# Optimization experiments

Measured on AMD Instinct MI355X. Metric: run time of the kernel, lower is better.

The kernel has to match this reference:

```python
import math
import jax, jax.numpy as jnp
from jax import lax
import numpy as np

D_MODEL = 1024
BATCH = 8
SEQ = 4096
DEPTH = 2

GROUP_WIDTH = D_MODEL // 4
D_MIX = 4 * GROUP_WIDTH
EPS = 1e-6

GLA_HEADS = 4
GLA_DK = GROUP_WIDTH // (2 * GLA_HEADS)
GLA_DV = GROUP_WIDTH // GLA_HEADS
GLA_GATE_RANK = 16
GLA_GATE_NORM = 16.0
GLA_CHUNK = 64

DIFF_HEADS = 4
DIFF_DH = GROUP_WIDTH // (2 * DIFF_HEADS)
DIFF_DV = 2 * DIFF_DH
DIFF_BLOCK = 128
ROPE_THETA = 10000.0

S5_CH = 16
S5_GROUPS = GROUP_WIDTH // S5_CH
S5_STATE = 64

LRU_WIDTH = GROUP_WIDTH
LRU_BLOCKS = 4
LRU_BLOCK = LRU_WIDTH // LRU_BLOCKS
LRU_CONV = 4
LRU_C = 8.0

D_FF = 4 * D_MODEL

SPLITS = (GLA_HEADS * GLA_DK, GLA_HEADS * GLA_DK, GLA_HEADS * GLA_DV, GLA_GATE_RANK, GLA_HEADS * GLA_DV,
          DIFF_HEADS * 2 * DIFF_DH, DIFF_HEADS * 2 * DIFF_DH, DIFF_HEADS * DIFF_DV,
          GROUP_WIDTH,
          LRU_WIDTH, LRU_WIDTH)
D_IN = sum(SPLITS)


def _rmsnorm(x, g):
    xf = x.astype(jnp.float32)
    y = xf * lax.rsqrt(jnp.mean(xf * xf, axis=-1, keepdims=True) + EPS) * g.astype(jnp.float32)
    return y.astype(x.dtype)


def _split_cols(p):
    offs = [int(o) for o in np.cumsum(SPLITS)[:-1]]
    return jnp.split(p, offs, axis=-1)


def _lin_combine(e1, e2):
    a1, b1 = e1
    a2, b2 = e2
    return (a2 * a1, a2 * b1 + b2)


def _gla(q, k, v, glr, og, w_gate, b_gate, norm_g):
    f32 = jnp.float32
    B, S, _ = q.shape
    H, DK, DV, C = GLA_HEADS, GLA_DK, GLA_DV, GLA_CHUNK
    NC = S // C

    def chunks(t, d):
        return t.astype(f32).reshape(B, NC, C, H, d).transpose(0, 3, 1, 2, 4)

    qc = chunks(q, DK) * (DK ** -0.5)
    kc = chunks(k, DK)
    vc = chunks(v, DV)
    g = jax.nn.log_sigmoid(glr.astype(f32) @ w_gate.astype(f32) + b_gate.astype(f32)) / GLA_GATE_NORM
    gc = g.reshape(B, NC, C, H, DK).transpose(0, 3, 1, 2, 4)
    bcum = jnp.cumsum(gc, axis=3)
    blast = bcum[:, :, :, -1:, :]
    q_dec = qc * jnp.exp(bcum)
    k_dec = kc * jnp.exp(-bcum)
    k_st = kc * jnp.exp(blast - bcum)
    mask = jnp.tril(jnp.ones((C, C), dtype=bool))
    attn = jnp.where(mask, jnp.einsum('bhncd,bhnjd->bhncj', q_dec, k_dec), 0.0)
    o = jnp.einsum('bhncj,bhnjv->bhncv', attn, vc)
    kv = jnp.einsum('bhncd,bhncv->bhndv', k_st, vc)
    dec = jnp.exp(blast[:, :, :, 0, :])

    def step(state, inp):
        d, kvn = inp
        return d[..., None] * state + kvn, state

    _, s_prev = lax.scan(step, jnp.zeros((B, H, DK, DV), f32),
                         (jnp.moveaxis(dec, 2, 0), jnp.moveaxis(kv, 2, 0)))
    s_prev = jnp.moveaxis(s_prev, 0, 2)
    o = o + jnp.einsum('bhncd,bhndv->bhncv', q_dec, s_prev)
    o = o.transpose(0, 2, 3, 1, 4).reshape(B, S, H, DV)
    o = _rmsnorm(o, norm_g) * jax.nn.silu(og.astype(f32).reshape(B, S, H, DV))
    return o.reshape(B, S, H * DV)


def _rope_tables(S, dh):
    inv = ROPE_THETA ** (-jnp.arange(0, dh, 2, dtype=jnp.float32) / dh)
    ang = jnp.arange(S, dtype=jnp.float32)[:, None] * inv[None, :]
    emb = jnp.concatenate([ang, ang], axis=-1)
    return jnp.cos(emb), jnp.sin(emb)


def _rope(x, cos, sin):
    c = cos[None, :, None, None, :].astype(x.dtype)
    s = sin[None, :, None, None, :].astype(x.dtype)
    x1, x2 = jnp.split(x, 2, axis=-1)
    return x * c + jnp.concatenate([-x2, x1], axis=-1) * s


def _diff_attn(q, k, v, lq1, lk1, lq2, lk2, norm_g, lam_init):
    f32 = jnp.float32
    B, S, _ = q.shape
    H, DH, DV, BLK = DIFF_HEADS, DIFF_DH, DIFF_DV, DIFF_BLOCK
    NB = S // BLK
    cos, sin = _rope_tables(S, DH)
    q = _rope(q.reshape(B, S, H, 2, DH), cos, sin) * (DH ** -0.5)
    k = _rope(k.reshape(B, S, H, 2, DH), cos, sin)
    v = v.reshape(B, S, H, DV)
    lam = (jnp.exp(jnp.sum(lq1.astype(f32) * lk1.astype(f32)))
           - jnp.exp(jnp.sum(lq2.astype(f32) * lk2.astype(f32))) + lam_init)
    qb = q.reshape(B, NB, BLK, H, 2, DH).transpose(1, 0, 2, 3, 4, 5)
    kpos = jnp.arange(S)

    def block(args):
        q_blk, i = args
        s = jnp.einsum('bqhcd,bkhcd->bhcqk', q_blk, k).astype(f32)
        qpos = i * BLK + jnp.arange(BLK)
        mask = kpos[None, :] <= qpos[:, None]
        p = jax.nn.softmax(jnp.where(mask, s, -jnp.inf), axis=-1)
        w = p[:, :, 0] - lam * p[:, :, 1]
        return jnp.einsum('bhqk,bkhv->bqhv', w.astype(v.dtype), v)

    o = lax.map(block, (qb, jnp.arange(NB)))
    o = o.transpose(1, 0, 2, 3, 4).reshape(B, S, H, DV)
    o = _rmsnorm(o, norm_g) * (1.0 - lam_init)
    return o.reshape(B, S, H * DV)


def _s5(u, log_step, a_re, a_im, b_re, b_im, c_re, c_im, d, w_glu, b_glu):
    f32 = jnp.float32
    B, S, W = u.shape
    G, P, CH = S5_GROUPS, S5_STATE, S5_CH
    uf = u.astype(f32)
    ug = uf.reshape(B, S, G, CH)
    step = jnp.exp(log_step.astype(f32))[:, None]
    lr, li = a_re.astype(f32), a_im.astype(f32)
    mag = jnp.exp(lr * step)
    ab_re = mag * jnp.cos(li * step)
    ab_im = mag * jnp.sin(li * step)
    den = lr * lr + li * li
    nr, ni = ab_re - 1.0, ab_im
    cr = (nr * lr + ni * li) / den
    ci = (ni * lr - nr * li) / den
    br, bi = b_re.astype(f32), b_im.astype(f32)
    bb_re = cr[..., None] * br - ci[..., None] * bi
    bb_im = cr[..., None] * bi + ci[..., None] * br
    bu_re = jnp.einsum('bsgh,gph->bsgp', ug, bb_re)
    bu_im = jnp.einsum('bsgh,gph->bsgp', ug, bb_im)
    ar = jnp.broadcast_to(ab_re[None, None], (1, S, G, P))
    ai = jnp.broadcast_to(ab_im[None, None], (1, S, G, P))

    def combine(e1, e2):
        a1r, a1i, b1r, b1i = e1
        a2r, a2i, b2r, b2i = e2
        return (a2r * a1r - a2i * a1i, a2r * a1i + a2i * a1r,
                a2r * b1r - a2i * b1i + b2r, a2r * b1i + a2i * b1r + b2i)

    _, _, xr, xi = lax.associative_scan(combine, (ar, ai, bu_re, bu_im), axis=1)
    y = (jnp.einsum('gqp,bsgp->bsgq', c_re.astype(f32), xr)
         - jnp.einsum('gqp,bsgp->bsgq', c_im.astype(f32), xi))
    y = y.reshape(B, S, W) + d.astype(f32) * uf
    y = jax.nn.gelu(y)
    return y * jax.nn.sigmoid(y @ w_glu.astype(f32) + b_glu.astype(f32))


def _rglru(xb, gate, conv_w, conv_b, w_a, b_a, w_x, b_x, lam):
    f32 = jnp.float32
    B, S, W = xb.shape
    xc = lax.conv_general_dilated(xb.astype(f32), conv_w.astype(f32)[:, None, :],
                                  window_strides=(1,), padding=[(LRU_CONV - 1, 0)],
                                  dimension_numbers=('NWC', 'WIO', 'NWC'),
                                  feature_group_count=W) + conv_b.astype(f32)
    xr = xc.reshape(B, S, LRU_BLOCKS, LRU_BLOCK)
    r = jax.nn.sigmoid(jnp.einsum('bsnc,ncd->bsnd', xr, w_a.astype(f32)).reshape(B, S, W) + b_a.astype(f32))
    i = jax.nn.sigmoid(jnp.einsum('bsnc,ncd->bsnd', xr, w_x.astype(f32)).reshape(B, S, W) + b_x.astype(f32))
    log_a = -LRU_C * r * jax.nn.softplus(-lam.astype(f32))
    a = jnp.exp(log_a)
    mult = jnp.sqrt(jnp.maximum(-jnp.expm1(2.0 * log_a), 1e-12))
    _, h = lax.associative_scan(_lin_combine, (a, mult * (i * xc)), axis=1)
    return h * jax.nn.gelu(gate.astype(f32))


def setup_inputs(seed: int = 0) -> dict:
    key = jax.random.key(seed)
    ks = iter(jax.random.split(key, 48))
    f32 = jnp.float32
    L = DEPTH

    def nrm(shape, scale):
        return jax.random.normal(next(ks), shape, f32) * scale

    def gain(shape):
        return 1.0 + 0.01 * jax.random.normal(next(ks), shape, f32)

    x = nrm((BATCH, SEQ, D_MODEL), 1.0)
    ln_mix_pre = gain((L, D_MODEL))
    ln_mix_post = gain((L, D_MODEL))
    ln_ffn_pre = gain((L, D_MODEL))
    ln_ffn_post = gain((L, D_MODEL))
    w_in = nrm((L, D_MODEL, D_IN), D_MODEL ** -0.5)
    w_out = nrm((L, D_MIX, D_MODEL), D_MIX ** -0.5)
    gla_w_gate = nrm((L, GLA_GATE_RANK, GLA_HEADS * GLA_DK), GLA_GATE_RANK ** -0.5)
    gla_b_gate = nrm((L, GLA_HEADS * GLA_DK), 0.01)
    gla_norm = gain((L, GLA_DV))
    diff_lq1 = nrm((L, DIFF_DH), 0.1)
    diff_lk1 = nrm((L, DIFF_DH), 0.1)
    diff_lq2 = nrm((L, DIFF_DH), 0.1)
    diff_lk2 = nrm((L, DIFF_DH), 0.1)
    diff_norm = gain((L, DIFF_DV))
    s5_log_step = jax.random.uniform(next(ks), (L, S5_GROUPS), f32,
                                     minval=math.log(1e-3), maxval=math.log(1e-1))
    s5_a_re = -0.5 + nrm((L, S5_GROUPS, S5_STATE), 0.01)
    s5_a_im = math.pi * jnp.arange(S5_STATE, dtype=f32)[None, None, :] + nrm((L, S5_GROUPS, S5_STATE), 0.01)
    s5_b_re = nrm((L, S5_GROUPS, S5_STATE, S5_CH), (2 * S5_CH) ** -0.5)
    s5_b_im = nrm((L, S5_GROUPS, S5_STATE, S5_CH), (2 * S5_CH) ** -0.5)
    s5_c_re = nrm((L, S5_GROUPS, S5_CH, S5_STATE), (2 * S5_STATE) ** -0.5)
    s5_c_im = nrm((L, S5_GROUPS, S5_CH, S5_STATE), (2 * S5_STATE) ** -0.5)
    s5_d = nrm((L, GROUP_WIDTH), 1.0)
    s5_w_glu = nrm((L, GROUP_WIDTH, GROUP_WIDTH), GROUP_WIDTH ** -0.5)
    s5_b_glu = nrm((L, GROUP_WIDTH), 0.01)
    lru_conv_w = nrm((L, LRU_CONV, LRU_WIDTH), LRU_CONV ** -0.5)
    lru_conv_b = nrm((L, LRU_WIDTH), 0.01)
    lru_w_a = nrm((L, LRU_BLOCKS, LRU_BLOCK, LRU_BLOCK), LRU_BLOCK ** -0.5)
    lru_b_a = nrm((L, LRU_WIDTH), 0.01)
    lru_w_x = nrm((L, LRU_BLOCKS, LRU_BLOCK, LRU_BLOCK), LRU_BLOCK ** -0.5)
    lru_b_x = nrm((L, LRU_WIDTH), 0.01)
    a_pow = jax.random.uniform(next(ks), (L, LRU_WIDTH), f32, minval=0.9, maxval=0.999)
    a0 = a_pow ** (1.0 / LRU_C)
    lru_lambda = jnp.log(a0) - jnp.log1p(-a0)
    ffn_w1 = nrm((L, D_MODEL, D_FF), D_MODEL ** -0.5)
    ffn_w2 = nrm((L, D_FF, D_MODEL), D_FF ** -0.5)
    return {"x": x, "ln_mix_pre": ln_mix_pre, "ln_mix_post": ln_mix_post,
            "ln_ffn_pre": ln_ffn_pre, "ln_ffn_post": ln_ffn_post,
            "w_in": w_in, "w_out": w_out,
            "gla_w_gate": gla_w_gate, "gla_b_gate": gla_b_gate, "gla_norm": gla_norm,
            "diff_lq1": diff_lq1, "diff_lk1": diff_lk1, "diff_lq2": diff_lq2, "diff_lk2": diff_lk2,
            "diff_norm": diff_norm,
# ... rest of the reference not shown
```

## Files before the change

kernel.hip:

```cpp
#include <hip/hip_runtime.h>
#include <hip/hip_cooperative_groups.h>
#include <cstdio>
#include <cstdint>
namespace cg = cooperative_groups;
namespace pg8 {
#define PG8_LAS __attribute__((address_space(3)))
typedef unsigned short bf16_t;
typedef short bf16x8 __attribute__((ext_vector_type(8)));
typedef float f32x4 __attribute__((ext_vector_type(4)));
typedef unsigned u32x4 __attribute__((ext_vector_type(4)));
constexpr int BM = 256, BK = 64, HALF = 128, HTB = HALF * BK * 2  , STAGE_BYTES = 8 * HTB, NXCD = 8, WGM = 8;

__host__ __device__ __forceinline__ int lds_byte(int r, int c) { const int st = (r >> 4) * 2 + (c >> 5), rr = r & 15, cc = c & 31, ob = rr * 64 + cc * 2; return st * 1024 + (ob ^ (((ob >> 9) & 1) << 5)); }
__host__ __device__ __forceinline__ void stage_rc(int b, int& R, int& C) { const int st = b / 1024, sb = b % 1024, swz = sb ^ (((sb >> 9) & 1) << 5); R = (st >> 1) * 16 + swz / 64; C = (st & 1) * 32 + (swz % 64) / 2; }
__host__ __device__ __forceinline__ int perm32(int rho) { const int n = rho >> 4, i = rho & 15; return 8 * (i >> 2) + 4 * n + (i & 3); }

struct Unit { int pm, pn; };
struct Gemm { const bf16_t* A; const bf16_t* Bt; int M, N, K; };

struct StaticOrder {
    int nM, nN, nwg, G, c;
    __host__ __device__ void init(int M, int N, int G_, int c_) { nM = M / BM; nN = N / BM; nwg = nM * nN; G = G_; c = c_; }
    __host__ __device__ bool next(int i, Unit& u) const {
        const long L = (long)i * G + c; if (L >= nwg) return false;
        int wgid = (int)L; { const int q = nwg / NXCD, r = nwg % NXCD, xcd = wgid % NXCD, off = wgid / NXCD; wgid = (xcd < r ? xcd * (q + 1) : r * (q + 1) + (xcd - r) * q) + off; }
        const int nig = WGM * nN, gid = wgid / nig, fm = gid * WGM, gsz = (nM - fm) < WGM ? (nM - fm) : WGM;
        u.pm = fm + ((wgid % nig) % gsz); u.pn = (wgid % nig) / gsz; return true;
    }
    __device__ __forceinline__ void a_ready(const Unit&) const {}
    __device__ __forceinline__ void done(const Unit&) const {}
};

__device__ __forceinline__ unsigned cvt_pk_bf16(float lo, float hi) { unsigned r; asm volatile("v_cvt_pk_bf16_f32 %0, %1, %2" : "=v"(r) : "v"(lo), "v"(hi)); return r; }
template <int ACT> struct EpiBf16 {
    static constexpr bool PERM = true, AFTER_DRAIN = false;
    bf16_t* O; int ldc;
    __device__ __forceinline__ void operator()(const f32x4 (&acc)[2][2][4][2], const Unit& u, int wr, int wc, int fr, int fq) const {
        const int row0 = u.pm * BM + wr * 64 + fr; const int col0 = u.pn * BM + wc * 32 + 8 * fq;
#pragma unroll
        for (int ai = 0; ai < 2; ++ai)
#pragma unroll
            for (int m = 0; m < 4; ++m) { bf16_t* rowp = O + (size_t)(row0 + ai * HALF + m * 16) * ldc + col0;
#pragma unroll
                for (int bj = 0; bj < 2; ++bj) { f32x4 v0 = acc[ai][bj][m][0], v1 = acc[ai][bj][m][1];
                    if (ACT == 2) {
#pragma unroll
                        for (int e = 0; e < 4; ++e) { float a = v0[e] > 0.f ? v0[e] : 0.f; v0[e] = a * a; float b = v1[e] > 0.f ? v1[e] : 0.f; v1[e] = b * b; } }
                    u32x4 w; w.x = cvt_pk_bf16(v0[0], v0[1]); w.y = cvt_pk_bf16(v0[2], v0[3]); w.z = cvt_pk_bf16(v1[0], v1[1]); w.w = cvt_pk_bf16(v1[2], v1[3]);
                    *(u32x4*)(rowp + bj * HALF) = w; } }
    }
    __device__ __forceinline__ void fused(f32x4 (&)[2][2][4][2], const Unit&, int, int, int, int, PG8_LAS unsigned char*, int, int) const {}
};
struct EpiGlu {
    static constexpr bool PERM = true, AFTER_DRAIN = false;
    const bf16_t* Y_; const float* bias_; bf16_t* O; int ldo, coff;
    __device__ __forceinline__ void operator()(const f32x4 (&acc)[2][2][4][2], const Unit& u, int wr, int wc, int fr, int fq) const {
        const int row0 = u.pm * BM + wr * 64 + fr; const int col0 = u.pn * BM + wc * 32 + 8 * fq;
// ... 354 lines not shown
  #undef START
  #undef RESC
  #undef ROT
}
constexpr int ATTN_LDS_BYTES=LDS_BYTES;
struct AttnTensors { const bf16* Q; const bf16* K; const bf16* V; bf16* O; };
struct AttnUnit { int bh; int qb; };
struct StaticOrder {
  int vcu,G;
  __device__ __forceinline__ explicit StaticOrder(int grid,int block):vcu((grid%8==0)?(block%8)*(grid/8)+block/8:block),G(grid){}
  __device__ __forceinline__ bool next(int i,AttnUnit&u)const{
    if(G==256){ if(i>=4)return false; const int s=vcu&3; u.bh=vcu>>2; u.qb=(i==0)?s:(i==1)?7-s:(i==2)?8+s:15-s; return true; }
    const int L=i*G+vcu; if(L>=BATCH*NHEAD*NQB)return false; u.bh=L/NQB; u.qb=NQB-1-(L%NQB); return true; }
  __device__ __forceinline__ void a_ready(const AttnUnit&)const{}
  __device__ __forceinline__ void done(const AttnUnit&)const{}
};
template<class Sched,int THRL=8> __device__ __forceinline__ void attn_phase(char*lds,const AttnTensors&T,const Sched&S){
  AttnUnit u;
  for(int i=0;S.next(i,u);++i){ S.a_ready(u); attn_unit<THRL>(u.bh/NHEAD,u.bh%NHEAD,u.qb,T.Q,T.K,T.V,T.O,lds); S.done(u); }
}
#undef SBAR
#undef WAIT_BAR
}
#define LAS __attribute__((address_space(3)))
typedef unsigned short bf16;
typedef float f32x4 __attribute__((ext_vector_type(4)));
typedef unsigned u32x4 __attribute__((ext_vector_type(4)));
typedef unsigned u32x2 __attribute__((ext_vector_type(2)));
constexpr int NB = 8, SEQ = 4096, T = NB * SEQ, DM = 1024, DFF = 4096, PP = 2560, NLAYER = 2, NWAVES = 8;
constexpr float EPS = 1e-6f;
constexpr int C_GQ = 0, C_GK = 128, C_GV = 256, C_GOG = 512, C_DQ = 768, C_DK = 1024, C_DV = 1280, C_SU = 1536, C_RX = 1792, C_RG = 2048, C_GLR = 2304;
__host__ __device__ __forceinline__ int win_src_col(int c) { return c < 512 ? c : (c < 2304 ? c + 16 : (c < 2320 ? 512 + (c - 2304) : -1)); }
constexpr size_t MiB = 1u << 20;
constexpr size_t WS_ROPE = 1 * MiB;
constexpr size_t WS_S5E = 2 * MiB;
constexpr size_t WS_LRUP = 3 * MiB;
constexpr size_t WS_LRUE = WS_LRUP + 512 * 1024;
constexpr size_t WS_GDEC = 4 * MiB;
constexpr size_t WS_WGLU = 5 * MiB;
constexpr size_t WS_WIN = 8 * MiB;
constexpr size_t WS_WOUT = 18 * MiB;
constexpr size_t WS_W1 = 22 * MiB;
constexpr size_t WS_W2 = 38 * MiB;
constexpr size_t WS_XF = 56 * MiB;
constexpr size_t WS_MIXO = 120 * MiB;
constexpr size_t WS_YS5 = 184 * MiB;
constexpr size_t WS_GLAS = 200 * MiB;
constexpr size_t WS_PROJ = 216 * MiB;
constexpr size_t WS_QP = 376 * MiB;
constexpr size_t WS_KP = 408 * MiB;
constexpr size_t WS_LH = 440 * MiB;
constexpr size_t WS_CP = 456 * MiB;
constexpr size_t WS_HID = 216 * MiB;
constexpr size_t WS_END = 472 * MiB;
constexpr int WLDS = 18432;
constexpr int LDS_BYTES = NWAVES * WLDS;
static_assert(LDS_BYTES >= pg8::STAGE_BYTES && LDS_BYTES >= attn_body::ATTN_LDS_BYTES, "lds");

__device__ __forceinline__ float bf2f(unsigned short b) { return __uint_as_float((unsigned)b << 16); }
__device__ __forceinline__ unsigned pk2(float lo, float hi) { return pg8::cvt_pk_bf16(lo, hi); }
__device__ __forceinline__ void unpack8(const u32x4 v, float* f) {
    f[0] = __uint_as_float(v.x << 16); f[1] = __uint_as_float(v.x & 0xffff0000u); f[2] = __uint_as_float(v.y << 16); f[3] = __uint_as_float(v.y & 0xffff0000u);
    f[4] = __uint_as_float(v.z << 16); f[5] = __uint_as_float(v.z & 0xffff0000u); f[6] = __uint_as_float(v.w << 16); f[7] = __uint_as_float(v.w & 0xffff0000u); }
__device__ __forceinline__ u32x4 pack8(const float* f) { u32x4 w; w.x = pk2(f[0], f[1]); w.y = pk2(f[2], f[3]); w.z = pk2(f[4], f[5]); w.w = pk2(f[6], f[7]); return w; }
__device__ __forceinline__ float sigmoidf_(float z) { return 1.f / (1.f + __expf(-z)); }
__device__ __forceinline__ float gelu_tanh(float x) { return x / (1.f + __expf(-1.5957691216057308f * (x + 0.044715f * x * x * x))); }
__device__ __forceinline__ float wave_sum(float v) {
#pragma unroll
    for (int o = 1; o < 64; o <<= 1) v += __shfl_xor(v, o);
    return v; }
#define WSYNC() asm volatile("s_waitcnt lgkmcnt(0)" ::: "memory")

struct Args { const float* in[34]; float* out; unsigned char* ws; };
typedef const float* const __attribute__((address_space(4)))* KIn;

template <bool WINMAP> __device__ __forceinline__ void transpose_item(const float* W, int K, int Nsrc, int Npad, bf16* WT, LAS float* scr, int item, int lane) {
    const int nblk = Npad / 32, kb = item / nblk, nb = item % nblk, k0 = 64 * kb, n0 = 32 * nb;
    const int nd = n0 + (lane & 31); const int ns = WINMAP ? win_src_col(nd) : nd;
#pragma unroll 8
    for (int i = 0; i < 32; ++i) { const int kk = 2 * i + (lane >> 5); scr[kk * 33 + (lane & 31)] = (ns >= 0) ? W[(size_t)(k0 + kk) * Nsrc + ns] : 0.f; }
    WSYNC();
    const int c = lane & 7;
#pragma unroll
    for (int j = 0; j < 4; ++j) { const int n = (lane >> 3) + 8 * j; const LAS float* s = scr + (8 * c) * 33 + n;
        u32x4 o; o.x = pk2(s[0 * 33], s[1 * 33]); o.y = pk2(s[2 * 33], s[3 * 33]); o.z = pk2(s[4 * 33], s[5 * 33]); o.w = pk2(s[6 * 33], s[7 * 33]);
        *(u32x4*)(WT + (size_t)(n0 + n) * K + k0 + 8 * c) = o; }
    WSYNC();
}
__device__ __forceinline__ void row_norm_to_bf16(const f32x4 (&v)[4], const float* g, bf16* orow, int lane) {
    float s = 0.f;
#pragma unroll
    for (int j = 0; j < 4; ++j) s += (v[j].x * v[j].x + v[j].y * v[j].y) + (v[j].z * v[j].z + v[j].w * v[j].w);
    const float rstd = rsqrtf(wave_sum(s) * (1.f / DM) + EPS);
#pragma unroll
    for (int j = 0; j < 4; ++j) { const f32x4 gg = *(const f32x4*)(g + 256 * j + 4 * lane);
        u32x2 w; w.x = pk2(v[j].x * rstd * gg.x, v[j].y * rstd * gg.y); w.y = pk2(v[j].z * rstd * gg.z, v[j].w * rstd * gg.w);
        *(u32x2*)(orow + 256 * j + 4 * lane) = w; }
}
__device__ __forceinline__ void phase_norm(const float* x, const float* g, bf16* XN, int gw, int NGW, int lane) {
    for (int m = gw; m < T; m += NGW) { f32x4 v[4];
#pragma unroll
        for (int j = 0; j < 4; ++j) v[j] = *(const f32x4*)(x + (size_t)m * DM + 256 * j + 4 * lane);
        row_norm_to_bf16(v, g, XN + (size_t)m * DM, lane); }
}
__device__ __forceinline__ void phase_res_norm(const float* xsrc, float* xdst, const bf16* Fb, const float* gpost, const float* gnext, bf16* XN, int gw, int NGW, int lane) {
    for (int m = gw; m < T; m += NGW) { f32x4 f[4], v[4]; float s = 0.f;
#pragma unroll
// ... 218 lines not shown
#pragma unroll
            for (int e = 0; e < 4; ++e) { ra += x4[e] * wa[4 * k4 + e]; ia += x4[e] * wx[4 * k4 + e]; } }
        const float own = XC[t * 64 + lane];
        const float r = sigmoidf_(ra), ig = sigmoidf_(ia), la = sp8 * r, a = __expf(la), mult = sqrtf(fmaxf(-expm1f(2.f * la), 1e-12f));
        h = a * h + mult * ig * own; cp *= a;
        LH[(r0 + t) * 256 + col] = (bf16)(pk2(h, 0.f) & 0xffffu); CP[(r0 + t) * 256 + col] = (bf16)(pk2(cp, 0.f) & 0xffffu); }
    PR[(size_t)(b * 64 + c) * 256 + col] = cp; EN[(size_t)(b * 64 + c) * 256 + col] = h;
    WSYNC();
}
__device__ __forceinline__ void phase_carries(float* GLAS, const float* GDEC, const float* LRUP, float* LRUE, int gid, int gsz) {
    for (int e = gid; e < 65536 + 2048; e += gsz) {
        if (e < 65536) { const int bh = e >> 11, dv = e & 2047, d = dv >> 6; float S = 0.f;
            for (int n = 0; n < 64; ++n) { const size_t idx = ((size_t)(bh * 64 + n)) * 2048 + dv; const float kv = GLAS[idx], dc = GDEC[(bh * 64 + n) * 32 + d]; GLAS[idx] = S; S = dc * S + kv; }
        } else { const int q = e - 65536, b = q >> 8, col = q & 255; float H = 0.f;
            for (int c = 0; c < 64; ++c) { const size_t idx = (size_t)(b * 64 + c) * 256 + col; const float p = LRUP[idx], en = LRUE[idx]; LRUE[idx] = H; H = p * H + en; } }
    }
}
__device__ __forceinline__ void phase_lru_out(const bf16* proj, const bf16* LH, const bf16* CP, const float* HIN, bf16* MIXO, int gid, int gsz) {
    for (int idx = gid; idx < T * 32; idx += gsz) { const int row = idx >> 5, c8 = (idx & 31) * 8, b = row >> 12, ch = (row & (SEQ - 1)) >> 6;
        float lh[8], cp[8], gt[8], o[8]; unpack8(*(const u32x4*)(LH + (size_t)row * 256 + c8), lh); unpack8(*(const u32x4*)(CP + (size_t)row * 256 + c8), cp);
        unpack8(*(const u32x4*)(proj + (size_t)row * PP + C_RG + c8), gt);
        const float* hp = HIN + (size_t)(b * 64 + ch) * 256 + c8; const f32x4 h0 = *(const f32x4*)hp, h1 = *(const f32x4*)(hp + 4);
        const float hin[8] = {h0.x, h0.y, h0.z, h0.w, h1.x, h1.y, h1.z, h1.w};
#pragma unroll
        for (int e = 0; e < 8; ++e) o[e] = (lh[e] + cp[e] * hin[e]) * gelu_tanh(gt[e]);
        *(u32x4*)(MIXO + (size_t)row * DM + 768 + c8) = pack8(o); }
}
__device__ __forceinline__ void phase_diff_out(int l, KIn in, const bf16* OP, bf16* MIXO, int gid, int gsz) {
    float s1 = 0.f, s2 = 0.f;
    for (int i = 0; i < 32; ++i) { s1 += in[10][l * 32 + i] * in[11][l * 32 + i]; s2 += in[12][l * 32 + i] * in[13][l * 32 + i]; }
    const float lam_init = 0.8f - 0.6f * expf(-0.3f * (float)l), lam = expf(s1) - expf(s2) + lam_init, osc = 1.f - lam_init;
    const float* dn = in[14] + l * 64;
    for (int idx = gid; idx < T * 32; idx += gsz) { const int row = idx >> 5, h = (idx >> 3) & 3, v8 = (idx & 7) * 8;
        float a[8], bq[8], o[8]; unpack8(*(const u32x4*)(OP + (size_t)row * 512 + (2 * h) * 64 + v8), a); unpack8(*(const u32x4*)(OP + (size_t)row * 512 + (2 * h + 1) * 64 + v8), bq);
        float ss = 0.f;
#pragma unroll
        for (int e = 0; e < 8; ++e) { o[e] = a[e] - lam * bq[e]; ss += o[e] * o[e]; }
        ss += __shfl_xor(ss, 1); ss += __shfl_xor(ss, 2); ss += __shfl_xor(ss, 4);
        const float rstd = rsqrtf(ss * (1.f / 64.f) + EPS) * osc;
#pragma unroll
        for (int e = 0; e < 8; ++e) o[e] = o[e] * rstd * dn[v8 + e];
        *(u32x4*)(MIXO + (size_t)row * DM + 256 + h * 64 + v8) = pack8(o); }
}

__device__ __forceinline__ void phase_glu_gate(const bf16* YS, const bf16* ZG, const float* bias, bf16* MIXO, int gid, int gsz) {
    for (int idx = gid; idx < T * 32; idx += gsz) { const int row = idx >> 5, c8 = (idx & 31) * 8;
        float y[8], z[8], o[8]; unpack8(*(const u32x4*)(YS + (size_t)row * 256 + c8), y); unpack8(*(const u32x4*)(ZG + (size_t)row * 256 + c8), z);
        const f32x4 b0 = *(const f32x4*)(bias + c8), b1 = *(const f32x4*)(bias + c8 + 4); const float bb[8] = {b0.x, b0.y, b0.z, b0.w, b1.x, b1.y, b1.z, b1.w};
#pragma unroll
        for (int e = 0; e < 8; ++e) o[e] = y[e] * sigmoidf_(z[e] + bb[e]);
        *(u32x4*)(MIXO + (size_t)row * DM + 512 + c8) = pack8(o); }
}

#define PH_BEGIN { int tid_ = threadIdx.x; asm volatile("" : "+v"(tid_)); KIn in; { auto kp_ = __builtin_amdgcn_kernarg_segment_ptr(); asm volatile("" : "+s"(kp_)); in = (KIn)kp_; } \
    float* out = (float*)in[34]; unsigned char* ws = (unsigned char*)in[35]; \
    const int tid = tid_, lane = tid & 63, wave = __builtin_amdgcn_readfirstlane(tid >> 6); int G_ = gridDim.x, bx_ = blockIdx.x; asm volatile("" : "+s"(G_), "+s"(bx_)); const int G = G_, bx = bx_; \
    const int gw = bx * NWAVES + wave, NGW = G * NWAVES, gid = bx * (NWAVES * 64) + tid, gsz = G * NWAVES * 64; LAS unsigned char* wl = lds + wave * WLDS; \
    (void)lane; (void)gw; (void)NGW; (void)gid; (void)gsz; (void)wl; (void)ws; (void)out;
#define PH_END }
#define WSB(off) ((bf16*)(ws + (off)))
#define WSF(off) ((float*)(ws + (off)))
__global__ void __launch_bounds__(NWAVES * 64) fwd_megakernel(Args args) {
    extern __shared__ __attribute__((aligned(16))) unsigned char lds_raw[];
    cg::grid_group grid = cg::this_grid();
    LAS unsigned char* lds = (LAS unsigned char*)lds_raw;

    PH_BEGIN
        LAS float* scr = (LAS float*)wl;
        constexpr int I_IN = 16 * 80, I_OUT = 16 * 32, I_1 = 16 * 128, I_2 = 64 * 32, I_G = 4 * 8, I_L = I_IN + I_OUT + I_1 + I_2 + I_G;
        for (int it = gw; it < NLAYER * I_L; it += NGW) { const int l = it / I_L; int r = it % I_L;
            if (r < I_IN) { transpose_item<true>(in[5] + (size_t)l * DM * 2320, DM, 2320, PP, WSB(WS_WIN) + (size_t)l * PP * DM, scr, r, lane); continue; } r -= I_IN;
            if (r < I_OUT) { transpose_item<false>(in[6] + (size_t)l * DM * DM, DM, DM, DM, WSB(WS_WOUT) + (size_t)l * DM * DM, scr, r, lane); continue; } r -= I_OUT;
            if (r < I_1) { transpose_item<false>(in[32] + (size_t)l * DM * DFF, DM, DFF, DFF, WSB(WS_W1) + (size_t)l * DM * DFF, scr, r, lane); continue; } r -= I_1;
            if (r < I_2) { transpose_item<false>(in[33] + (size_t)l * DM * DFF, DFF, DM, DM, WSB(WS_W2) + (size_t)l * DM * DFF, scr, r, lane); continue; } r -= I_2;
            transpose_item<false>(in[23] + (size_t)l * 65536, 256, 256, 256, WSB(WS_WGLU) + (size_t)l * 65536, scr, r, lane); }
        float* ROPE = WSF(WS_ROPE);
        for (int idx = gid; idx < SEQ * 16; idx += gsz) { const int pos = idx >> 4, j = idx & 15; const float inv = powf(10000.f, -(float)j * (1.f / 16.f)); const float ang = (float)pos * inv;
            ROPE[pos * 32 + j] = cosf(ang); ROPE[pos * 32 + 16 + j] = sinf(ang); }
        phase_norm(in[0], in[1], WSB(WS_XF), gw, NGW, lane);
    PH_END
    grid.sync();
#pragma unroll
    for (int l = 0; l < NLAYER; ++l) {
        PH_BEGIN
          pg8::Gemm g{WSB(WS_XF), WSB(WS_WIN) + (size_t)l * PP * DM, T, PP, DM}; pg8::StaticOrder S; S.init(T, PP, G, bx);
          pg8::EpiBf16<0> E{WSB(WS_PROJ), PP}; pg8::gemm_phase<pg8::EpiBf16<0>, pg8::StaticOrder, true, true>(lds, g, S, E);
        PH_END
        grid.sync();
        PH_BEGIN phase_rope(WSB(WS_PROJ), WSF(WS_ROPE), WSB(WS_QP), WSB(WS_KP), gid, gsz); PH_END
        PH_BEGIN for (int u = gw; u < 2048; u += NGW) gla_local_unit(u, WSB(WS_PROJ), in[7] + l * 2048, in[8] + l * 128, WSF(WS_GLAS), WSF(WS_GDEC), wl, lane); PH_END
        PH_BEGIN for (int u = gw; u < 2048; u += NGW) s5_local_unit(u, l, in, WSB(WS_PROJ), WSF(WS_S5E), wl, lane); PH_END
        PH_BEGIN for (int u = gw; u < 2048; u += NGW) lru_local_unit(u, l, in, WSB(WS_PROJ), WSF(WS_LRUP), WSF(WS_LRUE), WSB(WS_LH), WSB(WS_CP), wl, lane); PH_END
        grid.sync();
        PH_BEGIN for (int u = gw; u < 2048; u += NGW) s5_out_unit(u, l, in, WSB(WS_PROJ), WSF(WS_S5E), WSB(WS_YS5), wl, lane); PH_END
        PH_BEGIN phase_carries(WSF(WS_GLAS), WSF(WS_GDEC), WSF(WS_LRUP), WSF(WS_LRUE), gid, gsz); PH_END
        __syncthreads();
        PH_BEGIN
          const attn_body::AttnTensors AT{(const attn_body::bf16*)WSB(WS_QP), (const attn_body::bf16*)WSB(WS_KP), (const attn_body::bf16*)(WSB(WS_PROJ) + C_DV), (attn_body::bf16*)WSB(WS_QP)};
          const attn_body::StaticOrder S(G, bx); attn_body::attn_phase<attn_body::StaticOrder>((char*)lds_raw, AT, S);
        PH_END
        grid.sync();
        PH_BEGIN
          pg8::Gemm g{WSB(WS_YS5), WSB(WS_WGLU) + (size_t)l * 65536, T, 256, 256}; pg8::StaticOrder S; S.init(T, 256, G, bx);
          pg8::EpiBf16<0> E{WSB(WS_KP), 256}; pg8::gemm_phase<pg8::EpiBf16<0>, pg8::StaticOrder, true, true>(lds, g, S, E);
        PH_END
        PH_BEGIN for (int u = gw; u < 2048; u += NGW) gla_out_unit(u, WSB(WS_PROJ), in[7] + l * 2048, in[8] + l * 128, in[9] + l * 64, WSF(WS_GLAS), WSB(WS_MIXO), wl, lane); PH_END
        PH_BEGIN phase_lru_out(WSB(WS_PROJ), WSB(WS_LH), WSB(WS_CP), WSF(WS_LRUE), WSB(WS_MIXO), gid, gsz); PH_END
        PH_BEGIN phase_diff_out(l, in, WSB(WS_QP), WSB(WS_MIXO), gid, gsz); PH_END
        grid.sync();
        PH_BEGIN phase_glu_gate(WSB(WS_YS5), WSB(WS_KP), in[24] + l * 256, WSB(WS_MIXO), gid, gsz); PH_END
        grid.sync();
        PH_BEGIN
          pg8::Gemm g{WSB(WS_MIXO), WSB(WS_WOUT) + (size_t)l * DM * DM, T, DM, DM}; pg8::StaticOrder S; S.init(T, DM, G, bx);
          pg8::EpiBf16<0> E{WSB(WS_XF), DM}; pg8::gemm_phase<pg8::EpiBf16<0>, pg8::StaticOrder, true, true>(lds, g, S, E);
        PH_END
        grid.sync();
        PH_BEGIN phase_res_norm((l == 0) ? in[0] : out, out, WSB(WS_XF), in[2] + l * DM, in[3] + l * DM, WSB(WS_XF), gw, NGW, lane); PH_END
        grid.sync();
        PH_BEGIN
          pg8::Gemm g{WSB(WS_XF), WSB(WS_W1) + (size_t)l * DM * DFF, T, DFF, DM}; pg8::StaticOrder S; S.init(T, DFF, G, bx);
          pg8::EpiBf16<2> E{WSB(WS_HID), DFF}; pg8::gemm_phase<pg8::EpiBf16<2>, pg8::StaticOrder, true, true>(lds, g, S, E);
        PH_END
        grid.sync();
        PH_BEGIN
          pg8::Gemm g{WSB(WS_HID), WSB(WS_W2) + (size_t)l * DM * DFF, T, DM, DFF}; pg8::StaticOrder S; S.init(T, DM, G, bx);
          pg8::EpiBf16<0> E{WSB(WS_XF), DM}; pg8::gemm_phase<pg8::EpiBf16<0>, pg8::StaticOrder, true, true>(lds, g, S, E);
        PH_END
        grid.sync();
        PH_BEGIN phase_res_norm(out, out, WSB(WS_XF), in[4] + l * DM, (l + 1 < NLAYER) ? in[1] + (l + 1) * DM : nullptr, WSB(WS_XF), gw, NGW, lane); PH_END
        if (l + 1 < NLAYER) grid.sync();
    }
}

extern "C" void kernel_launch(void* const* d_in, const int* in_sizes, int n_in, void* d_out, int out_size, void* d_ws, size_t ws_size, hipStream_t stream) {
    static int grid = 0;
    if (grid == 0) {
        if (n_in != 34 || in_sizes[0] != T * DM || out_size != T * DM || ws_size < WS_END) { fprintf(stderr, "kernel_launch: unexpected shapes (n_in %d in0 %d out %d ws %zu)\n", n_in, n_in > 0 ? in_sizes[0] : -1, out_size, ws_size); grid = -1; return; }
        int dev = 0, cus = 0, per_cu = 0;
        if (hipGetDevice(&dev) != hipSuccess || hipDeviceGetAttribute(&cus, hipDeviceAttributeMultiprocessorCount, dev) != hipSuccess) { grid = -1; return; }
        if (hipFuncSetAttribute((const void*)fwd_megakernel, hipFuncAttributeMaxDynamicSharedMemorySize, LDS_BYTES) != hipSuccess) { fprintf(stderr, "kernel_launch: hipFuncSetAttribute failed\n"); grid = -1; return; }
        if (hipOccupancyMaxActiveBlocksPerMultiprocessor(&per_cu, (const void*)fwd_megakernel, NWAVES * 64, LDS_BYTES) != hipSuccess || per_cu < 1) { fprintf(stderr, "kernel_launch: occupancy query says %d\n", per_cu); grid = -1; return; }
        grid = cus;
    }
    if (grid < 0) return;
    Args a{};
    for (int i = 0; i < 34; ++i) a.in[i] = (const float*)d_in[i];
    a.out = (float*)d_out; a.ws = (unsigned char*)d_ws;
    void* kargs[] = {&a};
    hipError_t e = hipLaunchCooperativeKernel((const void*)fwd_megakernel, dim3(grid), dim3(NWAVES * 64), kargs, LDS_BYTES, stream);
    if (e != hipSuccess) fprintf(stderr, "kernel_launch: cooperative launch failed: %s (grid %d)\n", hipGetErrorString(e), grid);
}
```

Measured before the change: 3.572 ms.

## Replace cooperative grid.sync with hierarchical per-XCD atomic barrier

Replaces most cooperative-groups grid syncs with a custom two-level barrier: blocks first arrive on a per-XCD counter, then one leader per XCD arrives on a top-level counter. The goal is to cut cross-die atomic traffic and barrier latency across the roughly twenty grid-wide syncs per launch. It also sends the diff-attention output to a new workspace buffer instead of overwriting QP, and adds a control-region memset before each launch plus a DUP_MASK phase-duplication hook that is off by default. The risks are memory-ordering subtleties in the hand-written fences and spin timeouts that could silently break out of a barrier.

```diff
diff --git a/kernel.hip b/kernel.hip
--- a/kernel.hip
+++ b/kernel.hip
@@ -3,6 +3,7 @@
 #include <cstdio>
 #include <cstdint>
 namespace cg = cooperative_groups;
+#define DUP_MASK 0
 namespace pg8 {
 #define PG8_LAS __attribute__((address_space(3)))
 typedef unsigned short bf16_t;
@@ -463,7 +464,8 @@
 constexpr size_t WS_LH = 440 * MiB;
 constexpr size_t WS_CP = 456 * MiB;
 constexpr size_t WS_HID = 216 * MiB;
-constexpr size_t WS_END = 472 * MiB;
+constexpr size_t WS_OP = 472 * MiB;
+constexpr size_t WS_END = 504 * MiB;
 constexpr int WLDS = 18432;
 constexpr int LDS_BYTES = NWAVES * WLDS;
 static_assert(LDS_BYTES >= pg8::STAGE_BYTES && LDS_BYTES >= attn_body::ATTN_LDS_BYTES, "lds");
@@ -788,20 +790,101 @@
         *(u32x4*)(MIXO + (size_t)row * DM + 512 + c8) = pack8(o); }
 }
 
+#define XB_TMO      128
+#define XB_XCNT(j)  (256  + 64 * (j))
+#define XB_XSUB(j)  (1280 + 64 * (j))
+#define XB_XGEN(j)  (2304 + 64 * (j))
+#define XB_TOP      3328
+#define XB_TOPGEN   3392
+#define XCD_BAR_WORDS 3456
+#define XB_SPIN_CAP (1u << 18)
+
+__device__ __forceinline__ unsigned xb_ld(unsigned* p)              { return __hip_atomic_load(p, __ATOMIC_RELAXED, __HIP_MEMORY_SCOPE_AGENT); }
+__device__ __forceinline__ unsigned xb_add(unsigned* p, unsigned v) { return __hip_atomic_fetch_add(p, v, __ATOMIC_RELAXED, __HIP_MEMORY_SCOPE_AGENT); }
+__device__ __forceinline__ unsigned xb_xcc_id() { return (unsigned)__builtin_amdgcn_s_getreg((3 << 11) | 20) & 0xFu; }
+#define XB_SPIN(cond, bar) do { unsigned _sp = 0; while (cond) { __builtin_amdgcn_s_sleep(1); \
+    if ((++_sp & 255u) == 0u) { if (xb_ld(&(bar)[XB_TMO])) break; if (_sp > XB_SPIN_CAP) { atomicAdd(&(bar)[XB_TMO], 1u); break; } } } } while (0)
+
+struct XcdBarrier {
+    unsigned* bar; unsigned x;
+    volatile LAS unsigned* st;
+};
+
+__device__ __forceinline__ XcdBarrier xcd_barrier_post(unsigned* bar, volatile LAS unsigned* st) {
+    XcdBarrier b; b.bar = bar; b.x = xb_xcc_id(); b.st = st;
+    if (threadIdx.x == 0) (void)xb_add(&bar[XB_XCNT(b.x)], 1u);
+    return b;
+}
+__device__ __forceinline__ void xcd_barrier_complete(unsigned* bar, unsigned x, unsigned& nloc, unsigned& nx) {
+    const unsigned G = gridDim.x * gridDim.y * gridDim.z;
+    unsigned sum, cnt, mine, sp = 0u;
+    for (;;) {
+        sum = 0u; cnt = 0u; mine = 0u;
+#pragma unroll
+        for (unsigned j = 0; j < 16; ++j) { const unsigned c = xb_ld(&bar[XB_XCNT(j)]); sum += c; cnt += (c > 0u) ? 1u : 0u; mine = (j == x) ? c : mine; }
+        if (sum == G) break;
+        __builtin_amdgcn_s_sleep(1);
+        if ((++sp & 255u) == 0u) { if (xb_ld(&bar[XB_TMO])) break; if (sp > XB_SPIN_CAP) { atomicAdd(&bar[XB_TMO], 1u); break; } }
+    }
+    nloc = mine > 0u ? mine : 1u; nx = cnt > 0u ? cnt : 1u;
+}
+
+__device__ __forceinline__ void xcd_barrier(const XcdBarrier& b) {
+    asm volatile("s_waitcnt vmcnt(0)" ::: "memory");
+    __syncthreads();
+    if (threadIdx.x == 0) {
+        unsigned* bar = b.bar;
+        __builtin_amdgcn_s_waitcnt(0);
+        unsigned nloc = b.st[0], nx = b.st[1];
+        if (nloc == 0u) { xcd_barrier_complete(bar, b.x, nloc, nx); b.st[0] = nloc; b.st[1] = nx; }
+        const unsigned old = xb_add(&bar[XB_XSUB(b.x)], 1u);
+        const unsigned gen = old / nloc;
+        if (old + 1u == (gen + 1u) * nloc) {
+            __builtin_amdgcn_fence(__ATOMIC_RELEASE, "agent");
+            asm volatile("s_waitcnt vmcnt(0)" ::: "memory");
+            const unsigned og = xb_add(&bar[XB_TOP], 1u);
+            const unsigned tg = og / nx;
+            if (og + 1u == (tg + 1u) * nx) xb_add(&bar[XB_TOPGEN], 1u);
+            else XB_SPIN(xb_ld(&bar[XB_TOPGEN]) == tg, bar);
+            __builtin_amdgcn_fence(__ATOMIC_ACQUIRE, "agent");
+            xb_add(&bar[XB_XGEN(b.x)], 1u);
+            asm volatile("s_waitcnt vmcnt(0)" ::: "memory");
+        } else {
+            XB_SPIN(xb_ld(&bar[XB_XGEN(b.x)]) == gen, bar);
+            __builtin_amdgcn_fence(__ATOMIC_ACQUIRE, "agent");
+            asm volatile("s_waitcnt vmcnt(0)" ::: "memory");
+        }
+    }
+    __syncthreads();
+}
+
+constexpr size_t WS_CTL = 0;
+constexpr int CTL_ZERO_BYTES = 16384;
+constexpr int BAR_LDS_OFF = LDS_BYTES;
+constexpr int LDS_ALLOC = LDS_BYTES + 256;
+#define GRID_BAR() do { XcdBarrier b_; { auto kq_ = __builtin_amdgcn_kernarg_segment_ptr(); asm volatile("" : "+s"(kq_)); b_.bar = (unsigned*)(((KIn)kq_)[35]); } \
+    b_.x = xb_xcc_id(); b_.st = (volatile LAS unsigned*)(lds + BAR_LDS_OFF); xcd_barrier(b_); } while (0)
 #define PH_BEGIN { int tid_ = threadIdx.x; asm volatile("" : "+v"(tid_)); KIn in; { auto kp_ = __builtin_amdgcn_kernarg_segment_ptr(); asm volatile("" : "+s"(kp_)); in = (KIn)kp_; } \
     float* out = (float*)in[34]; unsigned char* ws = (unsigned char*)in[35]; \
     const int tid = tid_, lane = tid & 63, wave = __builtin_amdgcn_readfirstlane(tid >> 6); int G_ = gridDim.x, bx_ = blockIdx.x; asm volatile("" : "+s"(G_), "+s"(bx_)); const int G = G_, bx = bx_; \
     const int gw = bx * NWAVES + wave, NGW = G * NWAVES, gid = bx * (NWAVES * 64) + tid, gsz = G * NWAVES * 64; LAS unsigned char* wl = lds + wave * WLDS; \
     (void)lane; (void)gw; (void)NGW; (void)gid; (void)gsz; (void)wl; (void)ws; (void)out;
 #define PH_END }
+#ifndef DUP_MASK
+#define DUP_MASK 0
+#endif
+#define RUN(bit, ...) do { __VA_ARGS__ if (DUP_MASK & (bit)) { __syncthreads(); __VA_ARGS__ } } while (0)
 #define WSB(off) ((bf16*)(ws + (off)))
 #define WSF(off) ((float*)(ws + (off)))
 __global__ void __launch_bounds__(NWAVES * 64) fwd_megakernel(Args args) {
     extern __shared__ __attribute__((aligned(16))) unsigned char lds_raw[];
     cg::grid_group grid = cg::this_grid();
     LAS unsigned char* lds = (LAS unsigned char*)lds_raw;
-
-    PH_BEGIN
+    if (threadIdx.x < 2) ((volatile LAS unsigned*)(lds + BAR_LDS_OFF))[threadIdx.x] = 0u;
+    __syncthreads();
+    { auto kq_ = __builtin_amdgcn_kernarg_segment_ptr(); (void)xcd_barrier_post((unsigned*)(((KIn)kq_)[35]), (volatile LAS unsigned*)(lds + BAR_LDS_OFF)); }
+
+    RUN(16, PH_BEGIN
         LAS float* scr = (LAS float*)wl;
         constexpr int I_IN = 16 * 80, I_OUT = 16 * 32, I_1 = 16 * 128, I_2 = 64 * 32, I_G = 4 * 8, I_L = I_IN + I_OUT + I_1 + I_2 + I_G;
         for (int it = gw; it < NLAYER * I_L; it += NGW) { const int l = it / I_L; int r = it % I_L;
@@ -814,58 +897,59 @@
         for (int idx = gid; idx < SEQ * 16; idx += gsz) { const int pos = idx >> 4, j = idx & 15; const float inv = powf(10000.f, -(float)j * (1.f / 16.f)); const float ang = (float)pos * inv;
             ROPE[pos * 32 + j] = cosf(ang); ROPE[pos * 32 + 16 + j] = sinf(ang); }
         phase_norm(in[0], in[1], WSB(WS_XF), gw, NGW, lane);
-    PH_END
+    PH_END);
     grid.sync();
 #pragma unroll
     for (int l = 0; l < NLAYER; ++l) {
-        PH_BEGIN
+        RUN(1, PH_BEGIN
           pg8::Gemm g{WSB(WS_XF), WSB(WS_WIN) + (size_t)l * PP * DM, T, PP, DM}; pg8::StaticOrder S; S.init(T, PP, G, bx);
           pg8::EpiBf16<0> E{WSB(WS_PROJ), PP}; pg8::gemm_phase<pg8::EpiBf16<0>, pg8::StaticOrder, true, true>(lds, g, S, E);
-        PH_END
-        grid.sync();
-        PH_BEGIN phase_rope(WSB(WS_PROJ), WSF(WS_ROPE), WSB(WS_QP), WSB(WS_KP), gid, gsz); PH_END
-        PH_BEGIN for (int u = gw; u < 2048; u += NGW) gla_local_unit(u, WSB(WS_PROJ), in[7] + l * 2048, in[8] + l * 128, WSF(WS_GLAS), WSF(WS_GDEC), wl, lane); PH_END
-        PH_BEGIN for (int u = gw; u < 2048; u += NGW) s5_local_unit(u, l, in, WSB(WS_PROJ), WSF(WS_S5E), wl, lane); PH_END
-        PH_BEGIN for (int u = gw; u < 2048; u += NGW) lru_local_unit(u, l, in, WSB(WS_PROJ), WSF(WS_LRUP), WSF(WS_LRUE), WSB(WS_LH), WSB(WS_CP), wl, lane); PH_END
-        grid.sync();
-        PH_BEGIN for (int u = gw; u < 2048; u += NGW) s5_out_unit(u, l, in, WSB(WS_PROJ), WSF(WS_S5E), WSB(WS_YS5), wl, lane); PH_END
-        PH_BEGIN phase_carries(WSF(WS_GLAS), WSF(WS_GDEC), WSF(WS_LRUP), WSF(WS_LRUE), gid, gsz); PH_END
+        PH_END);
+        GRID_BAR();
+        RUN(2, PH_BEGIN phase_rope(WSB(WS_PROJ), WSF(WS_ROPE), WSB(WS_QP), WSB(WS_KP), gid, gsz); PH_END);
+        RUN(2, PH_BEGIN for (int u = gw; u < 2048; u += NGW) gla_local_unit(u, WSB(WS_PROJ), in[7] + l * 2048, in[8] + l * 128, WSF(WS_GLAS), WSF(WS_GDEC), wl, lane); PH_END);
+        RUN(2, PH_BEGIN for (int u = gw; u < 2048; u += NGW) s5_local_unit(u, l, in, WSB(WS_PROJ), WSF(WS_S5E), wl, lane); PH_END);
+        RUN(2, PH_BEGIN for (int u = gw; u < 2048; u += NGW) lru_local_unit(u, l, in, WSB(WS_PROJ), WSF(WS_LRUP), WSF(WS_LRUE), WSB(WS_LH), WSB(WS_CP), wl, lane); PH_END);
+        GRID_BAR();
+        RUN(8, PH_BEGIN for (int u = gw; u < 2048; u += NGW) s5_out_unit(u, l, in, WSB(WS_PROJ), WSF(WS_S5E), WSB(WS_YS5), wl, lane); PH_END);
+        RUN(0, PH_BEGIN phase_carries(WSF(WS_GLAS), WSF(WS_GDEC), WSF(WS_LRUP), WSF(WS_LRUE), gid, gsz); PH_END);
         __syncthreads();
-        PH_BEGIN
-          const attn_body::AttnTensors AT{(const attn_body::bf16*)WSB(WS_QP), (const attn_body::bf16*)WSB(WS_KP), (const attn_body::bf16*)(WSB(WS_PROJ) + C_DV), (attn_body::bf16*)WSB(WS_QP)};
+        RUN(4, PH_BEGIN
+          const attn_body::AttnTensors AT{(const attn_body::bf16*)WSB(WS_QP), (const attn_body::bf16*)WSB(WS_KP), (const attn_body::bf16*)(WSB(WS_PROJ) + C_DV), (attn_body::bf16*)WSB(WS_OP)};
           const attn_body::StaticOrder S(G, bx); attn_body::attn_phase<attn_body::StaticOrder>((char*)lds_raw, AT, S);
-        PH_END
-        grid.sync();
-        PH_BEGIN
+        PH_END);
+        GRID_BAR();
+        RUN(8, PH_BEGIN
           pg8::Gemm g{WSB(WS_YS5), WSB(WS_WGLU) + (size_t)l * 65536, T, 256, 256}; pg8::StaticOrder S; S.init(T, 256, G, bx);
           pg8::EpiBf16<0> E{WSB(WS_KP), 256}; pg8::gemm_phase<pg8::EpiBf16<0>, pg8::StaticOrder, true, true>(lds, g, S, E);
-        PH_END
-        PH_BEGIN for (int u = gw; u < 2048; u += NGW) gla_out_unit(u, WSB(WS_PROJ), in[7] + l * 2048, in[8] + l * 128, in[9] + l * 64, WSF(WS_GLAS), WSB(WS_MIXO), wl, lane); PH_END
-        PH_BEGIN phase_lru_out(WSB(WS_PROJ), WSB(WS_LH), WSB(WS_CP), WSF(WS_LRUE), WSB(WS_MIXO), gid, gsz); PH_END
-        PH_BEGIN phase_diff_out(l, in, WSB(WS_QP), WSB(WS_MIXO), gid, gsz); PH_END
-        grid.sync();
-        PH_BEGIN phase_glu_gate(WSB(WS_YS5), WSB(WS_KP), in[24] + l * 256, WSB(WS_MIXO), gid, gsz); PH_END
-        grid.sync();
-        PH_BEGIN
+        PH_END);
+        RUN(8, PH_BEGIN for (int u = gw; u < 2048; u += NGW) gla_out_unit(u, WSB(WS_PROJ), in[7] + l * 2048, in[8] + l * 128, in[9] + l * 64, WSF(WS_GLAS), WSB(WS_MIXO), wl, lane); PH_END);
+        RUN(8, PH_BEGIN phase_lru_out(WSB(WS_PROJ), WSB(WS_LH), WSB(WS_CP), WSF(WS_LRUE), WSB(WS_MIXO), gid, gsz); PH_END);
+        RUN(8, PH_BEGIN phase_diff_out(l, in, WSB(WS_OP), WSB(WS_MIXO), gid, gsz); PH_END);
+        GRID_BAR();
+        RUN(8, PH_BEGIN phase_glu_gate(WSB(WS_YS5), WSB(WS_KP), in[24] + l * 256, WSB(WS_MIXO), gid, gsz); PH_END);
+        GRID_BAR();
+        RUN(1, PH_BEGIN
           pg8::Gemm g{WSB(WS_MIXO), WSB(WS_WOUT) + (size_t)l * DM * DM, T, DM, DM}; pg8::StaticOrder S; S.init(T, DM, G, bx);
           pg8::EpiBf16<0> E{WSB(WS_XF), DM}; pg8::gemm_phase<pg8::EpiBf16<0>, pg8::StaticOrder, true, true>(lds, g, S, E);
-        PH_END
-        grid.sync();
-        PH_BEGIN phase_res_norm((l == 0) ? in[0] : out, out, WSB(WS_XF), in[2] + l * DM, in[3] + l * DM, WSB(WS_XF), gw, NGW, lane); PH_END
-        grid.sync();
-        PH_BEGIN
+        PH_END);
+        GRID_BAR();
+        RUN(0, PH_BEGIN phase_res_norm((l == 0) ? in[0] : out, out, WSB(WS_XF), in[2] + l * DM, in[3] + l * DM, WSB(WS_XF), gw, NGW, lane); PH_END);
+        GRID_BAR();
+        RUN(1, PH_BEGIN
           pg8::Gemm g{WSB(WS_XF), WSB(WS_W1) + (size_t)l * DM * DFF, T, DFF, DM}; pg8::StaticOrder S; S.init(T, DFF, G, bx);
           pg8::EpiBf16<2> E{WSB(WS_HID), DFF}; pg8::gemm_phase<pg8::EpiBf16<2>, pg8::StaticOrder, true, true>(lds, g, S, E);
-        PH_END
-        grid.sync();
-        PH_BEGIN
+        PH_END);
+        GRID_BAR();
+        RUN(1, PH_BEGIN
           pg8::Gemm g{WSB(WS_HID), WSB(WS_W2) + (size_t)l * DM * DFF, T, DM, DFF}; pg8::StaticOrder S; S.init(T, DM, G, bx);
           pg8::EpiBf16<0> E{WSB(WS_XF), DM}; pg8::gemm_phase<pg8::EpiBf16<0>, pg8::StaticOrder, true, true>(lds, g, S, E);
-        PH_END
-        grid.sync();
-        PH_BEGIN phase_res_norm(out, out, WSB(WS_XF), in[4] + l * DM, (l + 1 < NLAYER) ? in[1] + (l + 1) * DM : nullptr, WSB(WS_XF), gw, NGW, lane); PH_END
-        if (l + 1 < NLAYER) grid.sync();
-    }
+        PH_END);
+        GRID_BAR();
+        RUN(0, PH_BEGIN phase_res_norm(out, out, WSB(WS_XF), in[4] + l * DM, (l + 1 < NLAYER) ? in[1] + (l + 1) * DM : nullptr, WSB(WS_XF), gw, NGW, lane); PH_END);
+        if (l + 1 < NLAYER) GRID_BAR();
+    }
+    if (DUP_MASK & 32) { for (int i = 0; i < 20; ++i) GRID_BAR(); }
 }
 
 extern "C" void kernel_launch(void* const* d_in, const int* in_sizes, int n_in, void* d_out, int out_size, void* d_ws, size_t ws_size, hipStream_t stream) {
@@ -874,15 +958,16 @@
         if (n_in != 34 || in_sizes[0] != T * DM || out_size != T * DM || ws_size < WS_END) { fprintf(stderr, "kernel_launch: unexpected shapes (n_in %d in0 %d out %d ws %zu)\n", n_in, n_in > 0 ? in_sizes[0] : -1, out_size, ws_size); grid = -1; return; }
         int dev = 0, cus = 0, per_cu = 0;
         if (hipGetDevice(&dev) != hipSuccess || hipDeviceGetAttribute(&cus, hipDeviceAttributeMultiprocessorCount, dev) != hipSuccess) { grid = -1; return; }
-        if (hipFuncSetAttribute((const void*)fwd_megakernel, hipFuncAttributeMaxDynamicSharedMemorySize, LDS_BYTES) != hipSuccess) { fprintf(stderr, "kernel_launch: hipFuncSetAttribute failed\n"); grid = -1; return; }
-        if (hipOccupancyMaxActiveBlocksPerMultiprocessor(&per_cu, (const void*)fwd_megakernel, NWAVES * 64, LDS_BYTES) != hipSuccess || per_cu < 1) { fprintf(stderr, "kernel_launch: occupancy query says %d\n", per_cu); grid = -1; return; }
+        if (hipFuncSetAttribute((const void*)fwd_megakernel, hipFuncAttributeMaxDynamicSharedMemorySize, LDS_ALLOC) != hipSuccess) { fprintf(stderr, "kernel_launch: hipFuncSetAttribute failed\n"); grid = -1; return; }
+        if (hipOccupancyMaxActiveBlocksPerMultiprocessor(&per_cu, (const void*)fwd_megakernel, NWAVES * 64, LDS_ALLOC) != hipSuccess || per_cu < 1) { fprintf(stderr, "kernel_launch: occupancy query says %d\n", per_cu); grid = -1; return; }
         grid = cus;
     }
     if (grid < 0) return;
+    if (hipMemsetAsync((char*)d_ws + WS_CTL, 0, CTL_ZERO_BYTES, stream) != hipSuccess) { fprintf(stderr, "kernel_launch: memset failed\n"); return; }
     Args a{};
     for (int i = 0; i < 34; ++i) a.in[i] = (const float*)d_in[i];
     a.out = (float*)d_out; a.ws = (unsigned char*)d_ws;
     void* kargs[] = {&a};
-    hipError_t e = hipLaunchCooperativeKernel((const void*)fwd_megakernel, dim3(grid), dim3(NWAVES * 64), kargs, LDS_BYTES, stream);
+    hipError_t e = hipLaunchCooperativeKernel((const void*)fwd_megakernel, dim3(grid), dim3(NWAVES * 64), kargs, LDS_ALLOC, stream);
     if (e != hipSuccess) fprintf(stderr, "kernel_launch: cooperative launch failed: %s (grid %d)\n", hipGetErrorString(e), grid);
 }
```

New measurement: 3.206 ms. 1.11x faster.
